# Kernel tuning notes

Measured on AMD Instinct MI355X. Metric: run time of the kernel, lower is better.

The kernel has to match this reference:

```python
"""Hybrid decoder block: parallel MLA + stick-breaking attention branches merged by learned
per-channel sigmoid gates (Griffin-style), followed by a SwiGLU FFN. Every sub-layer uses
pre-RMSNorm with adaLN shift/scale/gate from a per-sequence conditioning vector c.

Inputs:
  x          (BATCH, SEQ, D_MODEL) float32   residual stream
  c          (BATCH, D_MODEL)      float32   conditioning vector
  positions  (BATCH, SEQ)          int32     absolute positions (rotary key/query)
  per-layer weights stacked along a leading DEPTH axis.
Output:
  (BATCH, SEQ, D_MODEL)
"""
import jax, jax.numpy as jnp
from jax import lax
import numpy as np

D_MODEL = 2048
BATCH = 4
SEQ = 4096
DEPTH = 1

N_HEADS_MLA = 8
Q_LORA_RANK = 512
KV_LORA_RANK = 512
QK_NOPE_DIM = 128
QK_ROPE_DIM = 64
QK_HEAD_DIM = QK_NOPE_DIM + QK_ROPE_DIM
V_HEAD_DIM = 128
MLA_WIDTH = N_HEADS_MLA * V_HEAD_DIM
N_HEADS_SB = 8
SB_HEAD_DIM = 128
SB_WIDTH = N_HEADS_SB * SB_HEAD_DIM
D_FF = -(-8 * D_MODEL // (3 * 256)) * 256
D_IN = Q_LORA_RANK + KV_LORA_RANK + QK_ROPE_DIM + 3 * SB_WIDTH + 2 * D_MODEL
Q_BLOCK = 128
ROPE_THETA = 10000.0
EPS = 1e-6


def _rms(x, g):
    xf = x.astype(jnp.float32)
    y = xf * lax.rsqrt(jnp.mean(xf * xf, axis=-1, keepdims=True) + EPS)
    return (y * g.astype(jnp.float32)).astype(x.dtype)


def _rope(x, pos):
    half = x.shape[-1] // 2
    freqs = ROPE_THETA ** (-jnp.arange(half, dtype=jnp.float32) / half)
    ang = pos.astype(jnp.float32)[..., None] * freqs
    cos = jnp.cos(ang)[:, :, None, :]
    sin = jnp.sin(ang)[:, :, None, :]
    xf = x.astype(jnp.float32)
    x1, x2 = xf[..., :half], xf[..., half:]
    return jnp.concatenate([x1 * cos - x2 * sin, x1 * sin + x2 * cos], axis=-1).astype(x.dtype)


def _mla_attention(q, k, v):
    S = q.shape[2]
    scale = QK_HEAD_DIM ** -0.5
    outs = []
    for i in range(S // Q_BLOCK):
        end = (i + 1) * Q_BLOCK
        qb = q[:, :, i * Q_BLOCK:end]
        s = jnp.einsum('bhqd,bhkd->bhqk', qb, k[:, :, :end]).astype(jnp.float32) * scale
        qi = i * Q_BLOCK + jnp.arange(Q_BLOCK)
        ki = jnp.arange(end)
        s = jnp.where(ki[None, :] <= qi[:, None], s, -jnp.inf)
        p = jax.nn.softmax(s, axis=-1).astype(v.dtype)
        outs.append(jnp.einsum('bhqk,bhkd->bhqd', p, v[:, :, :end]))
    return jnp.concatenate(outs, axis=2)


def _stick_breaking(q, k, v):
    S = q.shape[2]
    scale = SB_HEAD_DIM ** -0.5
    outs = []
    for i in range(S // Q_BLOCK):
        end = (i + 1) * Q_BLOCK
        qb = q[:, :, i * Q_BLOCK:end]
        z = jnp.einsum('bhqd,bhkd->bhqk', qb, k[:, :, :end]).astype(jnp.float32) * scale
        qi = i * Q_BLOCK + jnp.arange(Q_BLOCK)
        ki = jnp.arange(end)
        mask = ki[None, :] < qi[:, None]
        log_beta = jax.nn.log_sigmoid(z)
        log_one_minus = jnp.where(mask, jax.nn.log_sigmoid(-z), 0.0)
        tail = lax.cumsum(log_one_minus, axis=3, reverse=True) - log_one_minus
        a = jnp.where(mask, jnp.exp(log_beta + tail), 0.0).astype(v.dtype)
        outs.append(jnp.einsum('bhqk,bhkd->bhqd', a, v[:, :, :end]))
    return jnp.concatenate(outs, axis=2)


def _layer(x, c_act, pos, w_ada, b_ada, g_norm1, g_norm2, w_in, g_q_latent, g_kv_latent,
           w_uq, w_ukv, g_q_head, g_k_head, w_proj_mla, w_proj_sb, w_out, w_ffn_in, w_ffn_out):
    B, S, _ = x.shape
    ada = (c_act @ w_ada + b_ada)[:, None, :]
    sh1, sc1, gt1, sh2, sc2, gt2 = jnp.split(ada, 6, axis=-1)

    h = _rms(x, g_norm1) * (1 + sc1) + sh1
    proj = h @ w_in
    offs = np.cumsum([Q_LORA_RANK, KV_LORA_RANK, QK_ROPE_DIM, SB_WIDTH, SB_WIDTH, SB_WIDTH, D_MODEL])
    c_q, c_kv, k_pe, q_sb, k_sb, v_sb, gl_a, gl_b = jnp.split(proj, [int(o) for o in offs], axis=-1)

    q = (_rms(c_q, g_q_latent) @ w_uq).reshape(B, S, N_HEADS_MLA, QK_HEAD_DIM)
    kv = (_rms(c_kv, g_kv_latent) @ w_ukv).reshape(B, S, N_HEADS_MLA, QK_NOPE_DIM + V_HEAD_DIM)
    k_nope, v = kv[..., :QK_NOPE_DIM], kv[..., QK_NOPE_DIM:]
    k_pe_h = jnp.broadcast_to(k_pe[:, :, None, :], (B, S, N_HEADS_MLA, QK_ROPE_DIM))
    k = jnp.concatenate([k_nope, k_pe_h], axis=-1)
    q = _rms(q, g_q_head)
    k = _rms(k, g_k_head)
    q = jnp.concatenate([q[..., :QK_NOPE_DIM], _rope(q[..., QK_NOPE_DIM:], pos)], axis=-1)
    k = jnp.concatenate([k[..., :QK_NOPE_DIM], _rope(k[..., QK_NOPE_DIM:], pos)], axis=-1)
    y_a = _mla_attention(q.transpose(0, 2, 1, 3), k.transpose(0, 2, 1, 3), v.transpose(0, 2, 1, 3))
    y_a = y_a.transpose(0, 2, 1, 3).reshape(B, S, MLA_WIDTH)

    to_heads = lambda t: t.reshape(B, S, N_HEADS_SB, SB_HEAD_DIM).transpose(0, 2, 1, 3)
    y_b = _stick_breaking(to_heads(q_sb), to_heads(k_sb), to_heads(v_sb))
    y_b = y_b.transpose(0, 2, 1, 3).reshape(B, S, SB_WIDTH)

    merged = jax.nn.sigmoid(gl_a) * (y_a @ w_proj_mla) + jax.nn.sigmoid(gl_b) * (y_b @ w_proj_sb)
    x = x + gt1 * (merged @ w_out)

    h2 = _rms(x, g_norm2) * (1 + sc2) + sh2
    gate, up = jnp.split(h2 @ w_ffn_in, 2, axis=-1)
    x = x + gt2 * ((jax.nn.silu(gate) * up) @ w_ffn_out)
    return x


def setup_inputs(seed: int = 0) -> dict:
    key = jax.random.key(seed)
    ks = jax.random.split(key, 24)
    f32 = jnp.float32

    def nrm(k, shape, fan_in):
        return jax.random.normal(k, shape, f32) * (fan_in ** -0.5)

    def gain(k, n):
        return 1.0 + 0.02 * jax.random.normal(k, (DEPTH, n), f32)

    x = jax.random.normal(ks[0], (BATCH, SEQ, D_MODEL), f32)
    c = jax.random.normal(ks[1], (BATCH, D_MODEL), f32)
    offset = jax.random.randint(ks[2], (BATCH, 1), 0, 1024, dtype=jnp.int32)
    positions = offset + jnp.arange(SEQ, dtype=jnp.int32)[None, :]
    return {
        "x": x,
        "c": c,
        "positions": positions,
        "w_ada": nrm(ks[3], (DEPTH, D_MODEL, 6 * D_MODEL), D_MODEL),
        "b_ada": 0.02 * jax.random.normal(ks[4], (DEPTH, 6 * D_MODEL), f32),
        "g_norm1": gain(ks[5], D_MODEL),
        "g_norm2": gain(ks[6], D_MODEL),
        "w_in": nrm(ks[7], (DEPTH, D_MODEL, D_IN), D_MODEL),
        "g_q_latent": gain(ks[8], Q_LORA_RANK),
        "g_kv_latent": gain(ks[9], KV_LORA_RANK),
        "w_uq": nrm(ks[10], (DEPTH, Q_LORA_RANK, N_HEADS_MLA * QK_HEAD_DIM), Q_LORA_RANK),
        "w_ukv": nrm(ks[11], (DEPTH, KV_LORA_RANK, N_HEADS_MLA * (QK_NOPE_DIM + V_HEAD_DIM)), KV_LORA_RANK),
        "g_q_head": gain(ks[12], QK_HEAD_DIM),
        "g_k_head": gain(ks[13], QK_HEAD_DIM),
        "w_proj_mla": nrm(ks[14], (DEPTH, MLA_WIDTH, D_MODEL), MLA_WIDTH),
        "w_proj_sb": nrm(ks[15], (DEPTH, SB_WIDTH, D_MODEL), SB_WIDTH),
        "w_out": nrm(ks[16], (DEPTH, D_MODEL, D_MODEL), D_MODEL),
        "w_ffn_in": nrm(ks[17], (DEPTH, D_MODEL, 2 * D_FF), D_MODEL),
        "w_ffn_out": nrm(ks[18], (DEPTH, D_FF, D_MODEL), D_FF),
    }


def reference(x, c, positions, w_ada, b_ada, g_norm1, g_norm2, w_in, g_q_latent, g_kv_latent,
              w_uq, w_ukv, g_q_head, g_k_head, w_proj_mla, w_proj_sb, w_out, w_ffn_in, w_ffn_out):
    c_act = jax.nn.silu(c)
    for l in range(DEPTH):
        x = _layer(x, c_act, positions, w_ada[l], b_ada[l], g_norm1[l], g_norm2[l], w_in[l],
                   g_q_latent[l], g_kv_latent[l], w_uq[l], w_ukv[l], g_q_head[l], g_k_head[l],
                   w_proj_mla[l], w_proj_sb[l], w_out[l], w_ffn_in[l], w_ffn_out[l])
    return x
```

## Files before the change

kernel.hip:

```cpp
#include <hip/hip_runtime.h>
#include <hip/hip_cooperative_groups.h>
#include <cstdio>
#include <cstdint>
namespace cg = cooperative_groups;

#define LAS __attribute__((address_space(3)))
typedef unsigned short bf16;
typedef short bf16x8 __attribute__((ext_vector_type(8)));
typedef short s16x4 __attribute__((ext_vector_type(4)));
typedef float f32x2 __attribute__((ext_vector_type(2)));
typedef float f32x4 __attribute__((ext_vector_type(4)));
typedef float f32x16 __attribute__((ext_vector_type(16)));
typedef unsigned u32x4 __attribute__((ext_vector_type(4)));
typedef unsigned u32x2 __attribute__((ext_vector_type(2)));
typedef __bf16 bf16x2_t __attribute__((ext_vector_type(2)));

constexpr int NB = 4, SEQ = 4096, T = NB * SEQ, DM = 2048;
constexpr int NH = 8, DQK = 192, DFF = 5632, DIN = 8256, PLD = 8448;
constexpr int C_KPE = 1024, C_SBQ = 1280, C_SBK = 2304, C_SBV = 3328, C_GA = 4352, C_GB = 6400;
constexpr int ADA_N = 6 * DM;
constexpr int NPART = 32;
constexpr float EPS = 1e-6f;
constexpr size_t MiB = 1u << 20;
constexpr size_t WS_ADA = 0;
constexpr size_t WS_WIN = 1 * MiB, WS_WUQ = 34 * MiB, WS_WUKV = 36 * MiB, WS_WPA = 38 * MiB, WS_WPB = 42 * MiB, WS_WOUT = 46 * MiB, WS_WFI = 54 * MiB, WS_WFO = 98 * MiB;
constexpr size_t WS_PROJ = 120 * MiB;
constexpr size_t WS_KVRAW = 384 * MiB;
constexpr size_t WS_Y = 448 * MiB;
constexpr size_t WS_END = 512 * MiB;
constexpr size_t DO_K = 48 * MiB;

__device__ const float ROPE_FREQ[32] = {1.0f, 0.7498942613601685f, 0.5623413324356079f, 0.4216965138912201f, 0.3162277638912201f, 0.23713737726211548f, 0.17782793939113617f, 0.133352130651474f,
    0.10000000149011612f, 0.07498941570520401f, 0.05623413249850273f, 0.04216965287923813f, 0.03162277489900589f, 0.023713737726211548f, 0.017782794311642647f, 0.01333521492779255f,
    0.009999999776482582f, 0.007498941849917173f, 0.005623413249850273f, 0.0042169648222625256f, 0.003162277629598975f, 0.00237137358635664f, 0.0017782794311642647f, 0.0013335214462131262f,
    0.0010000000474974513f, 0.0007498942431993783f, 0.000562341301701963f, 0.0004216965171508491f, 0.0003162277571391314f, 0.00023713737027719617f, 0.00017782794020604342f, 0.0001333521504420787f};

__device__ __forceinline__ unsigned cvt_pk(float lo, float hi) { f32x2 v = {lo, hi}; bf16x2_t b = __builtin_convertvector(v, bf16x2_t); return __builtin_bit_cast(unsigned, b); }
__device__ __forceinline__ float bf_lo(unsigned u) { return __uint_as_float(u << 16); }
__device__ __forceinline__ float bf_hi(unsigned u) { return __uint_as_float(u & 0xffff0000u); }
__device__ __forceinline__ float bf2f(bf16 b) { return __uint_as_float((unsigned)b << 16); }
__device__ __forceinline__ bf16 f2bf(float f) { return (bf16)(cvt_pk(f, 0.f) & 0xffffu); }
__device__ __forceinline__ float wave_sum(float v) {
#pragma unroll
    for (int o = 1; o < 64; o <<= 1) v += __shfl_xor(v, o);
    return v;
}
__device__ __forceinline__ float fast_sigmoid(float x) { return __builtin_amdgcn_rcpf(1.0f + __expf(-x)); }

namespace pg8 {
constexpr int BM = 256, BK = 64, HALF = 128, HTB = HALF * BK * 2, STAGE_BYTES = 8 * HTB, NXCD = 8, WGM = 8;
__host__ __device__ __forceinline__ int lds_byte(int r, int c) { const int st = (r >> 4) * 2 + (c >> 5), rr = r & 15, cc = c & 31, ob = rr * 64 + cc * 2; return st * 1024 + (ob ^ (((ob >> 9) & 1) << 5)); }
__host__ __device__ __forceinline__ void stage_rc(int b, int& R, int& C) { const int st = b / 1024, sb = b % 1024, swz = sb ^ (((sb >> 9) & 1) << 5); R = (st >> 1) * 16 + swz / 64; C = (st & 1) * 32 + (swz % 64) / 2; }
__host__ __device__ __forceinline__ int perm32(int rho) { const int n = rho >> 4, i = rho & 15; return 8 * (i >> 2) + 4 * n + (i & 3); }
struct Unit { int pm, pn; };
struct Gemm { const bf16* A; const bf16* Bt; int M, N, K, lda, ldb; };
struct StaticOrder {
    int nM, nN, nwg, G, c;
    __device__ void init(int M, int N, int G_, int c_) { nM = M / BM; nN = N / BM; nwg = nM * nN; G = G_; c = c_; }
    __device__ bool next(int i, Unit& u) const {
        const long L = (long)i * G + c; if (L >= nwg) return false;
        int wgid = (int)L; { const int q = nwg / NXCD, r = nwg % NXCD, xcd = wgid % NXCD, off = wgid / NXCD; wgid = (xcd < r ? xcd * (q + 1) : r * (q + 1) + (xcd - r) * q) + off; }
        const int nig = WGM * nN, gid = wgid / nig, fm = gid * WGM, gsz = (nM - fm) < WGM ? (nM - fm) : WGM;
        u.pm = fm + ((wgid % nig) % gsz); u.pn = (wgid % nig) / gsz; return true;
    }
};
typedef f32x4 Acc[2][2][4][2];

struct EpiBf16 {
    bf16* O; int ldc;
    __device__ __forceinline__ void operator()(const Acc& acc, const Unit& u, int wr, int wc, int fr, int fq) const {
        const int row0 = u.pm * BM + wr * 64 + fr, col0 = u.pn * BM + wc * 32 + 8 * fq;
#pragma unroll
        for (int ai = 0; ai < 2; ++ai)
#pragma unroll
            for (int m = 0; m < 4; ++m) { bf16* rowp = O + (size_t)(row0 + ai * HALF + m * 16) * ldc + col0;
#pragma unroll
                for (int bj = 0; bj < 2; ++bj) { const f32x4 v0 = acc[ai][bj][m][0], v1 = acc[ai][bj][m][1];
                    u32x4 w; w.x = cvt_pk(v0[0], v0[1]); w.y = cvt_pk(v0[2], v0[3]); w.z = cvt_pk(v1[0], v1[1]); w.w = cvt_pk(v1[2], v1[3]);
                    *(u32x4*)(rowp + bj * HALF) = w; } }
    }
};
template <bool ACCUM> struct EpiGate {
    bf16* O; int ldc; const bf16* gate; int ldg;
    __device__ __forceinline__ void operator()(const Acc& acc, const Unit& u, int wr, int wc, int fr, int fq) const {
        const int row0 = u.pm * BM + wr * 64 + fr, col0 = u.pn * BM + wc * 32 + 8 * fq;
#pragma unroll
        for (int ai = 0; ai < 2; ++ai)
#pragma unroll
            for (int m = 0; m < 4; ++m) { const size_t row = (size_t)(row0 + ai * HALF + m * 16);
#pragma unroll
                for (int bj = 0; bj < 2; ++bj) {
                    const u32x4 g = *(const u32x4*)(gate + row * ldg + col0 + bj * HALF);
                    const f32x4 v0 = acc[ai][bj][m][0], v1 = acc[ai][bj][m][1];
                    float r[8];
                    r[0] = v0[0] * fast_sigmoid(bf_lo(g.x)); r[1] = v0[1] * fast_sigmoid(bf_hi(g.x)); r[2] = v0[2] * fast_sigmoid(bf_lo(g.y)); r[3] = v0[3] * fast_sigmoid(bf_hi(g.y));
                    r[4] = v1[0] * fast_sigmoid(bf_lo(g.z)); r[5] = v1[1] * fast_sigmoid(bf_hi(g.z)); r[6] = v1[2] * fast_sigmoid(bf_lo(g.w)); r[7] = v1[3] * fast_sigmoid(bf_hi(g.w));
                    bf16* op = O + row * ldc + col0 + bj * HALF;
                    if (ACCUM) { const u32x4 o = *(const u32x4*)op;
                        r[0] += bf_lo(o.x); r[1] += bf_hi(o.x); r[2] += bf_lo(o.y); r[3] += bf_hi(o.y); r[4] += bf_lo(o.z); r[5] += bf_hi(o.z); r[6] += bf_lo(o.w); r[7] += bf_hi(o.w); }
                    u32x4 w; w.x = cvt_pk(r[0], r[1]); w.y = cvt_pk(r[2], r[3]); w.z = cvt_pk(r[4], r[5]); w.w = cvt_pk(r[6], r[7]);
                    *(u32x4*)op = w; } }
    }
};
struct EpiRes {
    const float* base; float* out; const float* gt; int gt_ld;
    __device__ __forceinline__ void operator()(const Acc& acc, const Unit& u, int wr, int wc, int fr, int fq) const {
        const int row0 = u.pm * BM + wr * 64 + fr, col0 = u.pn * BM + wc * 32 + 8 * fq;
        const float* gp = gt + (size_t)((u.pm * BM) / SEQ) * gt_ld + col0;
        f32x4 gv[2][2];
#pragma unroll
        for (int bj = 0; bj < 2; ++bj)
#pragma unroll
            for (int n = 0; n < 2; ++n) gv[bj][n] = *(const f32x4*)(gp + bj * HALF + 4 * n);
#pragma unroll
        for (int ai = 0; ai < 2; ++ai)
#pragma unroll
            for (int m = 0; m < 4; ++m) { const size_t off = (size_t)(row0 + ai * HALF + m * 16) * DM + col0;
#pragma unroll
                for (int bj = 0; bj < 2; ++bj)
#pragma unroll
                    for (int n = 0; n < 2; ++n) { const f32x4 b = *(const f32x4*)(base + off + bj * HALF + 4 * n);
                        *(f32x4*)(out + off + bj * HALF + 4 * n) = b + gv[bj][n] * acc[ai][bj][m][n]; } }
    }
};
struct EpiSwiglu {
    bf16* O; int ldc;
    __device__ __forceinline__ void operator()(const Acc& acc, const Unit& u, int wr, int wc, int fr, int fq) const {
        const int row0 = u.pm * BM + wr * 64 + fr, col0 = u.pn * HALF + wc * 32 + 8 * fq;
#pragma unroll
        for (int ai = 0; ai < 2; ++ai)
#pragma unroll
            for (int m = 0; m < 4; ++m) { float r[8];
#pragma unroll
                for (int n = 0; n < 2; ++n)
#pragma unroll
                    for (int e = 0; e < 4; ++e) { const float g = acc[ai][0][m][n][e], up = acc[ai][1][m][n][e]; r[4 * n + e] = g * fast_sigmoid(g) * up; }
                u32x4 w; w.x = cvt_pk(r[0], r[1]); w.y = cvt_pk(r[2], r[3]); w.z = cvt_pk(r[4], r[5]); w.w = cvt_pk(r[6], r[7]);
                *(u32x4*)(O + (size_t)(row0 + ai * HALF + m * 16) * ldc + col0) = w; }
    }
};

template <class Epi>
__device__ __forceinline__ void gemm_phase(LAS unsigned char* lds, const Gemm g, const StaticOrder& S, const Epi& E) {
    int tid = threadIdx.x;
    asm volatile("" : "+v"(tid));
    const int wid = __builtin_amdgcn_readfirstlane(tid >> 6), lane = tid & 63, wr = wid >> 2, wc = wid & 3, fr = lane & 15, fq = lane >> 4;
    const int K = g.K, nt = K / BK;
    unsigned voffA[2], voffB[2];
#pragma unroll
    for (int i = 0; i < 2; ++i) { int R, C; stage_rc(tid * 16 + i * 8192, R, C); const int Rb = (R & ~31) + perm32(R & 31);
        voffA[i] = (unsigned)(R * g.lda + C) * 2u; voffB[i] = (unsigned)(Rb * g.ldb + C) * 2u; }
    const size_t kstep = (size_t)(BK * 2);
    const size_t hstepA = (size_t)HALF * g.lda * 2, hstepB = (size_t)HALF * g.ldb * 2;
    const size_t tstepA = 2 * hstepA, tstepB = 2 * hstepB;
    const unsigned ldsw = (unsigned)wid * 1024u;
    const int aoff = lds_byte(wr * 64 + fr, fq * 8), boff = lds_byte(wc * 32 + fr, fq * 8);
#define PG8_SA(b, h) (((b) * 2 + (h)) * HTB)
#define PG8_SB(b, h) ((4 + (b) * 2 + (h)) * HTB)
#define PG8_STAGE(bufoff, gbase, voff) do { _Pragma("unroll") for (int _i = 0; _i < 2; ++_i) \
        __builtin_amdgcn_global_load_lds((const unsigned*)((const char*)(gbase) + (voff)[_i]), (LAS unsigned*)(lds + (bufoff) + ldsw + _i * 8192), 16, 0, 0); } while (0)
#define PG8_LDA(dst, b, h) do { _Pragma("unroll") for (int m = 0; m < 4; ++m) _Pragma("unroll") for (int k = 0; k < 2; ++k) dst[m][k] = *(const LAS bf16x8*)(lds + PG8_SA(b, h) + aoff + m * 2048 + k * 1024); } while (0)
#define PG8_LDB(dst, b, h) do { _Pragma("unroll") for (int n = 0; n < 2; ++n) _Pragma("unroll") for (int k = 0; k < 2; ++k) dst[n][k] = *(const LAS bf16x8*)(lds + PG8_SB(b, h) + boff + n * 2048 + k * 1024); } while (0)
#define PG8_MMA(ai, bj, At, Bt) do { __builtin_amdgcn_s_setprio(1); _Pragma("unroll") for (int m = 0; m < 4; ++m) _Pragma("unroll") for (int n = 0; n < 2; ++n) _Pragma("unroll") for (int k = 0; k < 2; ++k) \
        acc[ai][bj][m][n] = __builtin_amdgcn_mfma_f32_16x16x32_bf16(Bt[n][k], At[m][k], acc[ai][bj][m][n], 0, 0, 0); __builtin_amdgcn_s_setprio(0); } while (0)
#define PG8_WAIT_V(n) asm volatile("s_waitcnt vmcnt(" #n ")" ::: "memory")
#define PG8_WAIT_L(n) asm volatile("s_waitcnt lgkmcnt(" #n ")" ::: "memory")
#define PG8_BAR __builtin_amdgcn_s_barrier()
#define PG8_SCHED __builtin_amdgcn_sched_barrier(0)
    Unit cur, nxt; int ui = 0;
    if (!S.next(0, cur)) return;
    Acc acc;
#pragma unroll
    for (int a = 0; a < 2; ++a)
#pragma unroll
        for (int b = 0; b < 2; ++b)
#pragma unroll
            for (int m = 0; m < 4; ++m)
#pragma unroll
                for (int n = 0; n < 2; ++n) acc[a][b][m][n] = (f32x4){0.f, 0.f, 0.f, 0.f};
    bf16x8 At[4][2], B0[2][2], B1[2][2];
    const char* cA = (const char*)g.A + (size_t)cur.pm * tstepA; const char* cB = (const char*)g.Bt + (size_t)cur.pn * tstepB;
    PG8_STAGE(PG8_SB(0, 0), cB, voffB); PG8_STAGE(PG8_SB(0, 1), cB + hstepB, voffB); PG8_STAGE(PG8_SA(0, 0), cA, voffA); PG8_STAGE(PG8_SA(0, 1), cA + hstepA, voffA);
    if (wr == 1) PG8_BAR;
    PG8_WAIT_V(2); PG8_BAR;
    PG8_STAGE(PG8_SB(1, 0), cB + kstep, voffB); PG8_STAGE(PG8_SA(1, 0), cA + kstep, voffA); PG8_STAGE(PG8_SB(1, 1), cB + hstepB + kstep, voffB);
    PG8_WAIT_V(6); PG8_BAR;
    for (;;) {
        const bool has_next = S.next(ui + 1, nxt);
        const char* nA = has_next ? (const char*)g.A + (size_t)nxt.pm * tstepA : cA; const char* nB = has_next ? (const char*)g.Bt + (size_t)nxt.pn * tstepB : cB;
        for (int t = 0; t < nt; t += 2) {
            const bool last = (t == nt - 2);
            const char* a1 = cA + (size_t)(t + 1) * kstep;
            const char* a2 = last ? nA : cA + (size_t)(t + 2) * kstep; const char* b2 = last ? nB : cB + (size_t)(t + 2) * kstep;
            const char* a3 = a2 + kstep; const char* b3 = b2 + kstep;
            PG8_LDB(B0, 0, 0); PG8_LDB(B1, 0, 1); PG8_SCHED; PG8_LDA(At, 0, 0); PG8_STAGE(PG8_SA(1, 1), a1 + hstepA, voffA);
            PG8_WAIT_V(8); PG8_WAIT_L(0); PG8_BAR; PG8_MMA(0, 0, At, B0); PG8_MMA(0, 1, At, B1); PG8_BAR; PG8_SCHED;
            PG8_LDA(At, 0, 1); PG8_STAGE(PG8_SB(0, 0), b2, voffB); PG8_STAGE(PG8_SB(0, 1), b2 + hstepB, voffB); PG8_STAGE(PG8_SA(0, 0), a2, voffA);
            PG8_WAIT_V(8); PG8_WAIT_L(0); PG8_BAR; PG8_MMA(1, 0, At, B0); PG8_MMA(1, 1, At, B1); PG8_BAR; PG8_SCHED;
            PG8_LDB(B0, 1, 0); PG8_LDB(B1, 1, 1); PG8_SCHED; PG8_LDA(At, 1, 0); PG8_STAGE(PG8_SA(0, 1), a2 + hstepA, voffA);
            PG8_WAIT_V(8); PG8_WAIT_L(0); PG8_BAR; PG8_MMA(0, 0, At, B0); PG8_MMA(0, 1, At, B1); PG8_BAR; PG8_SCHED;
            PG8_LDA(At, 1, 1); PG8_STAGE(PG8_SB(1, 0), b3, voffB); PG8_STAGE(PG8_SB(1, 1), b3 + hstepB, voffB); PG8_STAGE(PG8_SA(1, 0), a3, voffA);
            PG8_WAIT_V(8); PG8_WAIT_L(0); PG8_BAR; PG8_MMA(1, 0, At, B0); PG8_MMA(1, 1, At, B1); PG8_BAR; PG8_SCHED;
        }
        if (wr == 0) PG8_BAR;
        E(acc, cur, wr, wc, fr, fq);
        if (!has_next) break;
#pragma unroll
        for (int a = 0; a < 2; ++a)
#pragma unroll
            for (int b = 0; b < 2; ++b)
#pragma unroll
                for (int m = 0; m < 4; ++m)
#pragma unroll
                    for (int n = 0; n < 2; ++n) acc[a][b][m][n] = (f32x4){0.f, 0.f, 0.f, 0.f};
        cur = nxt; cA = nA; cB = nB; ++ui;
        if (wr == 1) PG8_BAR;
    }
    PG8_WAIT_V(0);
    PG8_BAR;
#undef PG8_SA
#undef PG8_SB
#undef PG8_STAGE
#undef PG8_LDA
#undef PG8_LDB
#undef PG8_MMA
#undef PG8_WAIT_V
#undef PG8_WAIT_L
#undef PG8_BAR
#undef PG8_SCHED
}
}

__device__ __forceinline__ int crow(int r, int hi) { return (r & 3) + 8 * (r >> 2) + 4 * hi; }
__device__ __forceinline__ s16x4 vtr(const LAS unsigned char* p) { typedef short v4i16_t __attribute__((ext_vector_type(4)));
    return __builtin_bit_cast(s16x4, __builtin_amdgcn_ds_read_tr16_b64_v4i16((LAS v4i16_t*)p)); }
constexpr int AT_K0 = 0, AT_K1 = 25600, AT_V0 = 51200, AT_V1 = 71680, AT_VROW = 320, AT_CNT = 92160;

template <bool SBK>
__device__ __forceinline__ void attn_unit(LAS unsigned char* lds, const bf16* __restrict__ Qp, int ldq, const bf16* __restrict__ Kp, int ldk,
                                          const bf16* __restrict__ Vp, int ldv, bf16* __restrict__ Op, int ldo, int q0, int tid, int wave, int lane) {
    constexpr int DK = SBK ? 128 : 192, NST = DK / 16, KROW = DK * 2 + 16, KCH = DK / 8, NKI = (64 * KCH) / 512;
    asm volatile("" : "+v"(tid), "+v"(lane));
    const int ql = lane & 31, hi = lane >> 5, qw0 = q0 + 32 * wave, myq = qw0 + ql;
    const int nt = (q0 + 256) / 64;
    bf16x8 qf[NST];
    { const bf16* qrow = Qp + (size_t)myq * ldq + 8 * hi;
#pragma unroll
      for (int st = 0; st < NST; ++st) qf[st] = *(const bf16x8*)(qrow + 16 * st); }
    unsigned kgo[NKI], kls[NKI], vgo[2], vls[2];
#pragma unroll
    for (int i = 0; i < NKI; ++i) { const int c = tid + 512 * i, row = c / KCH, cc = c % KCH; kgo[i] = (unsigned)(row * ldk + cc * 8); kls[i] = (unsigned)(row * KROW + cc * 16); }
#pragma unroll
    for (int i = 0; i < 2; ++i) { const int c = tid + 512 * i, row = c >> 4, cc = c & 15; vgo[i] = (unsigned)(row * ldv + cc * 8); vls[i] = (unsigned)(row * AT_VROW + cc * 16); }
    u32x4 kr[NKI], vr[2];
#define AT_LOAD(j) do { const bf16* kp_ = Kp + (size_t)(64 * (j)) * ldk; const bf16* vp_ = Vp + (size_t)(64 * (j)) * ldv; \
        _Pragma("unroll") for (int i = 0; i < NKI; ++i) kr[i] = *(const u32x4*)(kp_ + kgo[i]); \
        _Pragma("unroll") for (int i = 0; i < 2; ++i) vr[i] = *(const u32x4*)(vp_ + vgo[i]); } while (0)
#define AT_STORE(b) do { LAS unsigned char* kb_ = lds + ((b) ? AT_K1 : AT_K0); LAS unsigned char* vb_ = lds + ((b) ? AT_V1 : AT_V0); \
        _Pragma("unroll") for (int i = 0; i < NKI; ++i) *(LAS u32x4*)(kb_ + kls[i]) = kr[i]; \
        _Pragma("unroll") for (int i = 0; i < 2; ++i) *(LAS u32x4*)(vb_ + vls[i]) = vr[i]; } while (0)
    f32x16 o[4];
#pragma unroll
    for (int d = 0; d < 4; ++d)
#pragma unroll
        for (int i = 0; i < 16; ++i) o[d][i] = 0.f;
    float m_run = -INFINITY, l_run = 0.f, carry = 0.f;
    const float qk_scale = SBK ? 0.08838834764831845f : 0.07216878364870323f;
    const float c2 = qk_scale * 1.4426950408889634f;
    const unsigned koff = (unsigned)(ql * KROW + hi * 16);
    const unsigned voff = (unsigned)((4 * hi + ((lane >> 2) & 3)) * AT_VROW + (16 * ((lane >> 4) & 1) + 4 * (lane & 3)) * 2);

    LAS unsigned* dcnt = (LAS unsigned*)(lds + AT_CNT);
    bool wdone = false;
    if (SBK && tid == 0) { dcnt[0] = 0u; dcnt[1] = 0u; dcnt[2] = 0u; }
    __syncthreads();
    { const int j0 = SBK ? nt - 1 : 0; AT_LOAD(j0); AT_STORE(0); }
    __syncthreads();
#pragma unroll 1
    for (int jj = 0; jj < nt; ++jj) {
        const int j = SBK ? nt - 1 - jj : jj, k0 = 64 * j, b = jj & 1;
        const bool more = (jj + 1 < nt);
        if (more) { const int jn = SBK ? j - 1 : j + 1; AT_LOAD(jn); }
        const bool active = SBK ? (k0 < qw0 + 31 && !wdone) : (k0 <= qw0 + 31);
        if (active) {
            const LAS unsigned char* kb = lds + (b ? AT_K1 : AT_K0) + koff;
            f32x16 s0, s1;
#pragma unroll
            for (int i = 0; i < 16; ++i) { s0[i] = 0.f; s1[i] = 0.f; }
#pragma unroll
            for (int st = 0; st < NST; ++st) {
                const bf16x8 a0 = *(const LAS bf16x8*)(kb + st * 32), a1 = *(const LAS bf16x8*)(kb + 32 * KROW + st * 32);
                s0 = __builtin_amdgcn_mfma_f32_32x32x16_bf16(a0, qf[st], s0, 0, 0, 0);
                s1 = __builtin_amdgcn_mfma_f32_32x32x16_bf16(a1, qf[st], s1, 0, 0, 0);
                if ((st & 3) == 3) __builtin_amdgcn_sched_barrier(0);
            }
            if (!SBK) {
                const bool need_mask = (k0 + 63 > qw0);
                if (need_mask) {
#pragma unroll
                    for (int i = 0; i < 16; ++i) { const int key = k0 + crow(i, hi); if (key > myq) s0[i] = -INFINITY; if (key + 32 > myq) s1[i] = -INFINITY; }
                }
                float mx = s0[0];
#pragma unroll
                for (int i = 1; i < 16; ++i) mx = fmaxf(mx, s0[i]);
#pragma unroll
                for (int i = 0; i < 16; ++i) mx = fmaxf(mx, s1[i]);
                mx = fmaxf(mx, __shfl_xor(mx, 32));
                const float m_new = fmaxf(m_run, mx);
                const float alpha = __builtin_amdgcn_exp2f((m_run - m_new) * c2);
                m_run = m_new;
                const float mc = m_new * c2;
                float ls = 0.f;
#pragma unroll
                for (int i = 0; i < 16; ++i) { s0[i] = __builtin_amdgcn_exp2f(s0[i] * c2 - mc); ls += s0[i]; }
#pragma unroll
                for (int i = 0; i < 16; ++i) { s1[i] = __builtin_amdgcn_exp2f(s1[i] * c2 - mc); ls += s1[i]; }
                l_run = l_run * alpha + ls;
#pragma unroll
                for (int d = 0; d < 4; ++d)
#pragma unroll
                    for (int i = 0; i < 16; ++i) o[d][i] *= alpha;
            } else {
                const bool need_mask = (k0 + 63 >= qw0);
                float lomv[32], own[8], par[8];
#pragma unroll
                for (int sub = 0; sub < 2; ++sub)
#pragma unroll
                    for (int i = 0; i < 16; ++i) {
                        const float z = (sub ? s1[i] : s0[i]) * qk_scale;
                        const float e = __builtin_amdgcn_exp2f(-fabsf(z) * 1.4426950408889634f);
                        float lom = -(fmaxf(z, 0.f) + __builtin_amdgcn_logf(1.0f + e) * 0.6931471805599453f);
                        float lb = z + lom;
                        if (need_mask) { const int key = k0 + 32 * sub + crow(i, hi); if (key >= myq) { lom = 0.f; lb = -INFINITY; } }
                        lomv[16 * sub + i] = lom;
                        if (sub) s1[i] = lb; else s0[i] = lb;
                    }
#pragma unroll
                for (int m = 0; m < 8; ++m) { own[m] = (lomv[4 * m] + lomv[4 * m + 1]) + (lomv[4 * m + 2] + lomv[4 * m + 3]); par[m] = __shfl_xor(own[m], 32); }
                float Tm = 0.f;
#pragma unroll
                for (int m = 7; m >= 0; --m) {
                    float run = Tm + carry + (hi == 0 ? par[m] : 0.f);
#pragma unroll
                    for (int r = 3; r >= 0; --r) {
                        const int idx = 4 * m + r;
                        const float lb = (idx >= 16) ? s1[idx - 16] : s0[idx];
                        const float a = __builtin_amdgcn_exp2f((lb + run) * 1.4426950408889634f);
                        if (idx >= 16) s1[idx - 16] = a; else s0[idx] = a;
                        run += lomv[idx];
                    }
                    Tm += own[m] + par[m];
                }
                carry += Tm;
            }
            unsigned pk[16];
#pragma unroll
            for (int js = 0; js < 2; ++js)
#pragma unroll
                for (int w = 0; w < 4; ++w) { pk[4 * js + w] = cvt_pk(s0[8 * js + 2 * w], s0[8 * js + 2 * w + 1]); pk[8 + 4 * js + w] = cvt_pk(s1[8 * js + 2 * w], s1[8 * js + 2 * w + 1]); }
            const LAS unsigned char* vb = lds + (b ? AT_V1 : AT_V0) + voff;
#pragma unroll
            for (int dt = 0; dt < 4; ++dt) {
                __builtin_amdgcn_sched_barrier(0);
#pragma unroll
                for (int ks = 0; ks < 4; ++ks) {
                    const s16x4 lo = vtr(vb + (16 * ks) * AT_VROW + dt * 64), h4 = vtr(vb + (16 * ks + 8) * AT_VROW + dt * 64);
                    const bf16x8 A = (bf16x8){lo[0], lo[1], lo[2], lo[3], h4[0], h4[1], h4[2], h4[3]};
                    const u32x4 pw = (u32x4){pk[4 * ks], pk[4 * ks + 1], pk[4 * ks + 2], pk[4 * ks + 3]};
                    o[dt] = __builtin_amdgcn_mfma_f32_32x32x16_bf16(A, __builtin_bit_cast(bf16x8, pw), o[dt], 0, 0, 0);
                }
            }
        }
        if (SBK) {
            if (!wdone && k0 < qw0 + 31) wdone = __all(carry < -104.0f);
            if (wdone && lane == 0) __hip_atomic_fetch_add(dcnt + (jj % 3), 1u, __ATOMIC_RELAXED, __HIP_MEMORY_SCOPE_WORKGROUP);
        }
        if (more) AT_STORE(b ^ 1);
        __syncthreads();
        if (SBK) {
            if (tid == 0) dcnt[(jj + 2) % 3] = 0u;
            if (dcnt[jj % 3] == 8u) break;
        }
    }
#undef AT_LOAD
#undef AT_STORE
    float inv = 1.0f;
    if (!SBK) { const float lt = l_run + __shfl_xor(l_run, 32); inv = 1.0f / lt; }
    bf16* orow = Op + (size_t)myq * ldo + 4 * hi;
#pragma unroll
    for (int dt = 0; dt < 4; ++dt)
#pragma unroll
        for (int gi = 0; gi < 4; ++gi) {
            u32x2 w; w.x = cvt_pk(o[dt][4 * gi] * inv, o[dt][4 * gi + 1] * inv); w.y = cvt_pk(o[dt][4 * gi + 2] * inv, o[dt][4 * gi + 3] * inv);
            *(u32x2*)(orow + 32 * dt + 8 * gi) = w;
        }
}

struct Args {
    const float *x, *c; const int* pos; const float *w_ada, *b_ada, *g1, *g2, *w_in, *g_ql, *g_kvl, *w_uq, *w_ukv, *g_qh, *g_kh, *w_pa, *w_pb, *w_out, *w_fi, *w_fo;
    float* out; unsigned char* ws;
};

__device__ __forceinline__ void transpose_item(const float* __restrict__ W, int K, int N, bf16* __restrict__ WT, int k0, int n0, int dest_row0, const float* __restrict__ kgain, LAS float* scr, int lane) {
#pragma unroll 8
    for (int i = 0; i < 32; ++i) { const int kk = 2 * i + (lane >> 5); float v = W[(size_t)(k0 + kk) * N + n0 + (lane & 31)]; if (kgain) v *= kgain[k0 + kk]; scr[kk * 33 + (lane & 31)] = v; }
    asm volatile("s_waitcnt lgkmcnt(0)" ::: "memory");
    const int c = lane & 7;
#pragma unroll
    for (int j = 0; j < 4; ++j) { const int n = (lane >> 3) + 8 * j; const LAS float* s = scr + (8 * c) * 33 + n;
        u32x4 o; o.x = cvt_pk(s[0 * 33], s[1 * 33]); o.y = cvt_pk(s[2 * 33], s[3 * 33]); o.z = cvt_pk(s[4 * 33], s[5 * 33]); o.w = cvt_pk(s[6 * 33], s[7 * 33]);
        *(u32x4*)(WT + (size_t)(dest_row0 + n) * K + k0 + 8 * c) = o; }
    asm volatile("s_waitcnt lgkmcnt(0)" ::: "memory");
}

__device__ __forceinline__ void p0_prologue(const Args& a, LAS unsigned char* lds, int gw, int NGW, int wave, int lane) {
    unsigned char* ws = a.ws;
    float* part = (float*)(ws + WS_KVRAW);
    for (int it = gw; it < 48 * NPART; it += NGW) {
        const int cgp = it % 48, kc = it / 48;
        float sv[4];
#pragma unroll
        for (int b = 0; b < 4; ++b) { const float cv = a.c[b * DM + kc * 64 + lane]; sv[b] = cv * fast_sigmoid(cv); }
        f32x4 acc[4];
#pragma unroll
        for (int b = 0; b < 4; ++b) acc[b] = (f32x4){0.f, 0.f, 0.f, 0.f};
        const float* wp = a.w_ada + (size_t)(kc * 64) * ADA_N + cgp * 256 + lane * 4;
#pragma unroll 8
        for (int kk = 0; kk < 64; ++kk) {
            const f32x4 w = *(const f32x4*)(wp + (size_t)kk * ADA_N);
#pragma unroll
            for (int b = 0; b < 4; ++b) { const float s = __uint_as_float(__builtin_amdgcn_readlane(__float_as_uint(sv[b]), kk)); acc[b] += w * s; }
        }
#pragma unroll
        for (int b = 0; b < 4; ++b) *(f32x4*)(part + (size_t)(kc * 4 + b) * ADA_N + cgp * 256 + lane * 4) = acc[b];
    }
    LAS float* scr = (LAS float*)(lds + wave * 8704);
    bf16* Win = (bf16*)(ws + WS_WIN); bf16* Wuq = (bf16*)(ws + WS_WUQ); bf16* Wukv = (bf16*)(ws + WS_WUKV); bf16* Wpa = (bf16*)(ws + WS_WPA); bf16* Wpb = (bf16*)(ws + WS_WPB);
    bf16* Wout = (bf16*)(ws + WS_WOUT); bf16* Wfi = (bf16*)(ws + WS_WFI); bf16* Wfo = (bf16*)(ws + WS_WFO);
    constexpr int I_IN = (DM / 64) * (DIN / 32), I_UQ = (512 / 64) * (1536 / 32), I_UKV = (512 / 64) * (2048 / 32), I_P = (1024 / 64) * (DM / 32), I_OUT = (DM / 64) * (DM / 32),
                  I_FI = (DM / 64) * (2 * DFF / 32), I_FO = (DFF / 64) * (DM / 32);
    constexpr int NITEMS = I_IN + I_UQ + I_UKV + 2 * I_P + I_OUT + I_FI + I_FO;
    for (int it = gw; it < NITEMS; it += NGW) {
        int r = it;
        if (r < I_FI) { const int nblk = 2 * DFF / 32, kb = r / nblk, nb = r % nblk; const int n0 = 32 * nb; const int jn = n0 < DFF ? n0 : n0 - DFF;
            const int dest = 256 * (jn / 128) + (jn % 128) + (n0 < DFF ? 0 : 128);
            transpose_item(a.w_fi, DM, 2 * DFF, Wfi, 64 * kb, n0, dest, nullptr, scr, lane); continue; } r -= I_FI;
        if (r < I_IN) { const int nblk = DIN / 32, kb = r / nblk, nb = r % nblk; const int n0 = 32 * nb; const int dest = n0 < 1088 ? n0 : n0 + 192;
            transpose_item(a.w_in, DM, DIN, Win, 64 * kb, n0, dest, nullptr, scr, lane); continue; } r -= I_IN;
        if (r < I_FO) { const int nblk = DM / 32, kb = r / nblk, nb = r % nblk; transpose_item(a.w_fo, DFF, DM, Wfo, 64 * kb, 32 * nb, 32 * nb, nullptr, scr, lane); continue; } r -= I_FO;
        if (r < I_OUT) { const int nblk = DM / 32, kb = r / nblk, nb = r % nblk; transpose_item(a.w_out, DM, DM, Wout, 64 * kb, 32 * nb, 32 * nb, nullptr, scr, lane); continue; } r -= I_OUT;
        if (r < I_P) { const int nblk = DM / 32, kb = r / nblk, nb = r % nblk; transpose_item(a.w_pa, 1024, DM, Wpa, 64 * kb, 32 * nb, 32 * nb, nullptr, scr, lane); continue; } r -= I_P;
        if (r < I_P) { const int nblk = DM / 32, kb = r / nblk, nb = r % nblk; transpose_item(a.w_pb, 1024, DM, Wpb, 64 * kb, 32 * nb, 32 * nb, nullptr, scr, lane); continue; } r -= I_P;
        if (r < I_UQ) { const int nblk = 1536 / 32, kb = r / nblk, nb = r % nblk; transpose_item(a.w_uq, 512, 1536, Wuq, 64 * kb, 32 * nb, 32 * nb, a.g_ql, scr, lane); continue; } r -= I_UQ;
        { const int nblk = 2048 / 32, kb = r / nblk, nb = r % nblk; transpose_item(a.w_ukv, 512, 2048, Wukv, 64 * kb, 32 * nb, 32 * nb, a.g_kvl, scr, lane); }
    }
    for (int p = gw * 64 + lane; p < 192 * DM / 8; p += NGW * 64) *(u32x4*)(Win + (size_t)1088 * DM + (size_t)p * 8) = (u32x4){0u, 0u, 0u, 0u};
}

__device__ __forceinline__ void norm_rows(const float* __restrict__ src, bf16* __restrict__ dst, const LAS float* scale, const LAS float* shift, int row0, int wave, int lane) {
#pragma unroll 1
    for (int r = 0; r < 8; ++r) {
        const int row = row0 + wave * 8 + r;
        const f32x4* xr = (const f32x4*)(src + (size_t)row * DM) + lane;
        f32x4 v[8]; float ss = 0.f;
#pragma unroll
        for (int j = 0; j < 8; ++j) { v[j] = xr[64 * j]; ss += (v[j].x * v[j].x + v[j].y * v[j].y) + (v[j].z * v[j].z + v[j].w * v[j].w); }
        const float rstd = 1.0f / sqrtf(wave_sum(ss) * (1.0f / DM) + EPS);
        u32x2* orow = (u32x2*)(dst + (size_t)row * DM) + lane;
#pragma unroll
        for (int j = 0; j < 8; ++j) { const int col = 4 * (64 * j + lane); const f32x4 sc = *(const LAS f32x4*)(scale + col), sh = *(const LAS f32x4*)(shift + col);
            const f32x4 y = v[j] * rstd * sc + sh; u32x2 w; w.x = cvt_pk(y.x, y.y); w.y = cvt_pk(y.z, y.w); orow[64 * j] = w; }
    }
}

__global__ void __launch_bounds__(512, 2) fwd_megakernel(Args a) {
    extern __shared__ __attribute__((aligned(16))) unsigned char lds_raw[];
    LAS unsigned char* lds = (LAS unsigned char*)lds_raw;
    cg::grid_group grid = cg::this_grid();
    const int tid = threadIdx.x, lane = tid & 63, wave = __builtin_amdgcn_readfirstlane(tid >> 6);
    const int G = gridDim.x, bx = blockIdx.x;
    const int vcu = (G % 8 == 0) ? (bx % 8) * (G / 8) + bx / 8 : bx;
    const int gw = vcu * 8 + wave, NGW = G * 8;
    unsigned char* ws = a.ws;
    float* ada = (float*)(ws + WS_ADA);
    float* part = (float*)(ws + WS_KVRAW);
    bf16* Win = (bf16*)(ws + WS_WIN); bf16* Wuq = (bf16*)(ws + WS_WUQ); bf16* Wukv = (bf16*)(ws + WS_WUKV); bf16* Wpa = (bf16*)(ws + WS_WPA); bf16* Wpb = (bf16*)(ws + WS_WPB);
    bf16* Wout = (bf16*)(ws + WS_WOUT); bf16* Wfi = (bf16*)(ws + WS_WFI); bf16* Wfo = (bf16*)(ws + WS_WFO);
    bf16* proj = (bf16*)(ws + WS_PROJ); bf16* act = (bf16*)(ws + WS_PROJ);
    bf16* kvraw = (bf16*)(ws + WS_KVRAW); bf16* merged = (bf16*)(ws + WS_KVRAW);
    bf16* ybuf = (bf16*)(ws + WS_Y); bf16* h2 = (bf16*)(ws + WS_Y);
    bf16* hbuf = (bf16*)a.out; bf16* qbuf = (bf16*)a.out; bf16* kbuf = (bf16*)((unsigned char*)a.out + DO_K);
    LAS float* tscale = (LAS float*)lds; LAS float* tshift = (LAS float*)(lds + 8192);

    p0_prologue(a, lds, gw, NGW, wave, lane);
    grid.sync();

    for (int e = bx * 512 + tid; e < NB * ADA_N; e += G * 512) { const int b = e / ADA_N, n = e % ADA_N; float v = a.b_ada[n];
        for (int p = 0; p < NPART; ++p) v += part[(size_t)(p * 4 + b) * ADA_N + n];
        ada[e] = v; }
    for (int ch = bx; ch < T / 64; ch += G) {
        const int b = (ch * 64) / SEQ;
        __syncthreads();
        for (int d = tid; d < DM; d += 512) { float sh = a.b_ada[d], sc = a.b_ada[DM + d];
            for (int p = 0; p < NPART; ++p) { sh += part[(size_t)(p * 4 + b) * ADA_N + d]; sc += part[(size_t)(p * 4 + b) * ADA_N + DM + d]; }
            tscale[d] = a.g1[d] * (1.0f + sc); tshift[d] = sh; }
        __syncthreads();
        norm_rows(a.x, hbuf, tscale, tshift, ch * 64, wave, lane);
    }
    grid.sync();

    { pg8::Gemm g{hbuf, Win, T, PLD, DM, DM, DM}; pg8::StaticOrder S; S.init(T, PLD, G, bx); pg8::EpiBf16 E{proj, PLD}; pg8::gemm_phase(lds, g, S, E); }
    grid.sync();

    { pg8::Gemm g{proj, Wuq, T, 1536, 512, PLD, 512}; pg8::StaticOrder S; S.init(T, 1536, G, bx); pg8::EpiBf16 E{qbuf, 1536}; pg8::gemm_phase(lds, g, S, E); }
    { pg8::Gemm g{proj + 512, Wukv, T, 2048, 512, PLD, 512}; pg8::StaticOrder S; S.init(T, 2048, G, bx); pg8::EpiBf16 E{kvraw, 2048}; pg8::gemm_phase(lds, g, S, E); }
    grid.sync();

    for (int t = gw; t < T; t += NGW) {
        const bf16* prow = proj + (size_t)t * PLD;
        float aq, akv;
        { const u32x4 u = *(const u32x4*)(prow + lane * 8); float s = bf_lo(u.x) * bf_lo(u.x) + bf_hi(u.x) * bf_hi(u.x) + bf_lo(u.y) * bf_lo(u.y) + bf_hi(u.y) * bf_hi(u.y)
              + bf_lo(u.z) * bf_lo(u.z) + bf_hi(u.z) * bf_hi(u.z) + bf_lo(u.w) * bf_lo(u.w) + bf_hi(u.w) * bf_hi(u.w);
          aq = 1.0f / sqrtf(wave_sum(s) * (1.0f / 512.0f) + EPS); }
        { const u32x4 u = *(const u32x4*)(prow + 512 + lane * 8); float s = bf_lo(u.x) * bf_lo(u.x) + bf_hi(u.x) * bf_hi(u.x) + bf_lo(u.y) * bf_lo(u.y) + bf_hi(u.y) * bf_hi(u.y)
              + bf_lo(u.z) * bf_lo(u.z) + bf_hi(u.z) * bf_hi(u.z) + bf_lo(u.w) * bf_lo(u.w) + bf_hi(u.w) * bf_hi(u.w);
          akv = 1.0f / sqrtf(wave_sum(s) * (1.0f / 512.0f) + EPS); }
        const float kpe = bf2f(prow[C_KPE + lane]);
        const float ang = (float)a.pos[t] * ROPE_FREQ[lane & 31];
        double rev = (double)ang * 0.15915494309189535; rev -= __builtin_rint(rev);
        const float sn = __builtin_amdgcn_sinf((float)rev), cs = __builtin_amdgcn_cosf((float)rev);
        const float gq0 = a.g_qh[lane], gq1 = a.g_qh[64 + lane], gq2 = a.g_qh[128 + lane];
        const float gk0 = a.g_kh[lane], gk1 = a.g_kh[64 + lane], gk2 = a.g_kh[128 + lane];
        bf16* qrow = qbuf + (size_t)t * 1536; bf16* krow = kbuf + (size_t)t * 1536; bf16* kvrow = kvraw + (size_t)t * 2048;
#pragma unroll 2
        for (int h = 0; h < NH; ++h) {
            { bf16* qh = qrow + h * DQK;
              const float e0 = bf2f(qh[lane]) * aq, e1 = bf2f(qh[64 + lane]) * aq, e2 = bf2f(qh[128 + lane]) * aq;
              const float rstd = 1.0f / sqrtf(wave_sum(e0 * e0 + e1 * e1 + e2 * e2) * (1.0f / DQK) + EPS);
              const float f2 = e2 * rstd * gq2, pf = __shfl_xor(f2, 32);
              const float rot = lane < 32 ? f2 * cs - pf * sn : pf * sn + f2 * cs;
              qh[lane] = f2bf(e0 * rstd * gq0); qh[64 + lane] = f2bf(e1 * rstd * gq1); qh[128 + lane] = f2bf(rot); }
            { const bf16* kn = kvrow + h * 256; bf16* kh = krow + h * DQK;
              const float e0 = bf2f(kn[lane]) * akv, e1 = bf2f(kn[64 + lane]) * akv, e2 = kpe;
              const float rstd = 1.0f / sqrtf(wave_sum(e0 * e0 + e1 * e1 + e2 * e2) * (1.0f / DQK) + EPS);
              const float f2 = e2 * rstd * gk2, pf = __shfl_xor(f2, 32);
              const float rot = lane < 32 ? f2 * cs - pf * sn : pf * sn + f2 * cs;
              kh[lane] = f2bf(e0 * rstd * gk0); kh[64 + lane] = f2bf(e1 * rstd * gk1); kh[128 + lane] = f2bf(rot); }
            { unsigned* vp = (unsigned*)(kvrow + h * 256 + 128) + lane; const unsigned u = *vp; *vp = cvt_pk(bf_lo(u) * akv, bf_hi(u) * akv); }
        }
    }
    grid.sync();

    for (int su = vcu; su < 256; su += G) {
        const int bh = su >> 3, p = su & 7, b = bh >> 3, h = bh & 7;
        const size_t r0 = (size_t)b * SEQ;
#pragma unroll 1
        for (int half = 0; half < 2; ++half) {
            const int qb = half ? 15 - p : p;
            attn_unit<false>(lds, qbuf + r0 * 1536 + h * DQK, 1536, kbuf + r0 * 1536 + h * DQK, 1536, kvraw + r0 * 2048 + h * 256 + 128, 2048, ybuf + r0 * DM + h * 128, DM, qb * 256, tid, wave, lane);
            attn_unit<true>(lds, proj + r0 * PLD + C_SBQ + h * 128, PLD, proj + r0 * PLD + C_SBK + h * 128, PLD, proj + r0 * PLD + C_SBV + h * 128, PLD, ybuf + r0 * DM + 1024 + h * 128, DM, qb * 256, tid, wave, lane);
        }
    }
    grid.sync();

    { pg8::Gemm g{ybuf, Wpa, T, DM, 1024, DM, 1024}; pg8::StaticOrder S; S.init(T, DM, G, bx); pg8::EpiGate<false> E{merged, DM, proj + C_GA, PLD}; pg8::gemm_phase(lds, g, S, E); }
    { pg8::Gemm g{ybuf + 1024, Wpb, T, DM, 1024, DM, 1024}; pg8::StaticOrder S; S.init(T, DM, G, bx); pg8::EpiGate<true> E{merged, DM, proj + C_GB, PLD}; pg8::gemm_phase(lds, g, S, E); }
    grid.sync();

    { pg8::Gemm g{merged, Wout, T, DM, DM, DM, DM}; pg8::StaticOrder S; S.init(T, DM, G, bx); pg8::EpiRes E{a.x, a.out, ada + 2 * DM, ADA_N}; pg8::gemm_phase(lds, g, S, E); }
    grid.sync();

    for (int ch = bx; ch < T / 64; ch += G) {
        const int b = (ch * 64) / SEQ;
        __syncthreads();
        for (int d = tid; d < DM; d += 512) { tscale[d] = a.g2[d] * (1.0f + ada[b * ADA_N + 4 * DM + d]); tshift[d] = ada[b * ADA_N + 3 * DM + d]; }
        __syncthreads();
        norm_rows(a.out, h2, tscale, tshift, ch * 64, wave, lane);
    }
    grid.sync();

    { pg8::Gemm g{h2, Wfi, T, 2 * DFF, DM, DM, DM}; pg8::StaticOrder S; S.init(T, 2 * DFF, G, bx); pg8::EpiSwiglu E{act, DFF}; pg8::gemm_phase(lds, g, S, E); }
    grid.sync();

    { pg8::Gemm g{act, Wfo, T, DM, DFF, DFF, DFF}; pg8::StaticOrder S; S.init(T, DM, G, bx); pg8::EpiRes E{a.out, a.out, ada + 5 * DM, ADA_N}; pg8::gemm_phase(lds, g, S, E); }
}

constexpr int LDS_BYTES = 147456;
extern "C" void kernel_launch(void* const* d_in, const int* in_sizes, int n_in, void* d_out, int out_size, void* d_ws, size_t ws_size, hipStream_t stream) {
    static int grid = 0;
    if (grid == 0) {
        if (n_in != 19 || out_size != T * DM || ws_size < WS_END) { fprintf(stderr, "kernel_launch: unexpected problem (n_in %d out %d ws %zu)\n", n_in, out_size, ws_size); grid = -1; return; }
        int dev = 0, cus = 0, per_cu = 0;
        hipGetDevice(&dev); hipDeviceGetAttribute(&cus, hipDeviceAttributeMultiprocessorCount, dev);
        if (hipFuncSetAttribute((const void*)fwd_megakernel, hipFuncAttributeMaxDynamicSharedMemorySize, LDS_BYTES) != hipSuccess) { fprintf(stderr, "kernel_launch: hipFuncSetAttribute failed\n"); grid = -1; return; }
        if (hipOccupancyMaxActiveBlocksPerMultiprocessor(&per_cu, (const void*)fwd_megakernel, 512, LDS_BYTES) != hipSuccess || per_cu < 1) { fprintf(stderr, "kernel_launch: occupancy query failed (%d)\n", per_cu); per_cu = 1; }
        (void)hipGetLastError();
        grid = cus * (per_cu > 1 ? 1 : per_cu);
    }
    if (grid < 0) return;
    Args a{};
    a.x = (const float*)d_in[0]; a.c = (const float*)d_in[1]; a.pos = (const int*)d_in[2]; a.w_ada = (const float*)d_in[3]; a.b_ada = (const float*)d_in[4];
    a.g1 = (const float*)d_in[5]; a.g2 = (const float*)d_in[6]; a.w_in = (const float*)d_in[7]; a.g_ql = (const float*)d_in[8]; a.g_kvl = (const float*)d_in[9];
    a.w_uq = (const float*)d_in[10]; a.w_ukv = (const float*)d_in[11]; a.g_qh = (const float*)d_in[12]; a.g_kh = (const float*)d_in[13]; a.w_pa = (const float*)d_in[14];
    a.w_pb = (const float*)d_in[15]; a.w_out = (const float*)d_in[16]; a.w_fi = (const float*)d_in[17]; a.w_fo = (const float*)d_in[18];
    a.out = (float*)d_out; a.ws = (unsigned char*)d_ws;
    void* args[] = {&a};
    hipError_t e = hipLaunchCooperativeKernel((const void*)fwd_megakernel, dim3(grid), dim3(512), args, LDS_BYTES, stream);
    if (e != hipSuccess) fprintf(stderr, "kernel_launch: cooperative launch failed: %s (grid %d)\n", hipGetErrorString(e), grid);
}
```

Baseline: 2.551 ms.

## Replace cooperative grid.sync with hierarchical per-XCD atomic barrier

Adds a two-level software grid barrier: blocks first arrive on a counter for their own XCD, then one block per XCD arrives on a top-level counter, and the release is broadcast back through per-XCD generation words. All grid.sync calls after the prologue use this barrier. It is meant to reduce cross-die atomic traffic and barrier latency across the many phases of the megakernel. In exchange it adds a memset of the barrier area before each launch, spin loops with timeout escapes that could let blocks proceed unsynchronised, and relies on hand-placed fences for memory ordering.

```diff
diff --git a/kernel.hip b/kernel.hip
--- a/kernel.hip
+++ b/kernel.hip
@@ -22,6 +22,8 @@
 constexpr int NPART = 32;
 constexpr float EPS = 1e-6f;
 constexpr size_t MiB = 1u << 20;
+constexpr size_t WS_BAR = 512 * 1024;
+constexpr int LDS_MISC = 131072 + 512;
 constexpr size_t WS_ADA = 0;
 constexpr size_t WS_WIN = 1 * MiB, WS_WUQ = 34 * MiB, WS_WUKV = 36 * MiB, WS_WPA = 38 * MiB, WS_WPB = 42 * MiB, WS_WOUT = 46 * MiB, WS_WFI = 54 * MiB, WS_WFO = 98 * MiB;
 constexpr size_t WS_PROJ = 120 * MiB;
@@ -473,6 +475,67 @@
     }
 }
 
+#define XB_TMO      128
+#define XB_XCNT(j)  (256  + 64 * (j))
+#define XB_XSUB(j)  (1280 + 64 * (j))
+#define XB_XGEN(j)  (2304 + 64 * (j))
+#define XB_TOP      3328
+#define XB_TOPGEN   3392
+#define XCD_BAR_WORDS 3456
+#define XB_SPIN_CAP (1u << 20)
+__device__ __forceinline__ unsigned xb_ld(unsigned* p)              { return __hip_atomic_load(p, __ATOMIC_RELAXED, __HIP_MEMORY_SCOPE_AGENT); }
+__device__ __forceinline__ unsigned xb_add(unsigned* p, unsigned v) { return __hip_atomic_fetch_add(p, v, __ATOMIC_RELAXED, __HIP_MEMORY_SCOPE_AGENT); }
+__device__ __forceinline__ unsigned xb_xcc_id() { return (unsigned)__builtin_amdgcn_s_getreg((3 << 11) | 20) & 0xFu; }
+#define XB_SPIN(cond, bar) do { unsigned _sp = 0; while (cond) { __builtin_amdgcn_s_sleep(1); \
+    if ((++_sp & 255u) == 0u) { if (xb_ld(&(bar)[XB_TMO])) break; if (_sp > XB_SPIN_CAP) { atomicAdd(&(bar)[XB_TMO], 1u); break; } } } } while (0)
+struct XcdBarrier { unsigned* bar; unsigned x; volatile LAS unsigned* st; };
+__device__ __forceinline__ XcdBarrier xcd_barrier_post(unsigned* bar, volatile LAS unsigned* st) {
+    XcdBarrier b; b.bar = bar; b.x = xb_xcc_id(); b.st = st;
+    if (threadIdx.x == 0) (void)xb_add(&bar[XB_XCNT(b.x)], 1u);
+    return b;
+}
+__device__ __forceinline__ void xcd_barrier_complete(unsigned* bar, unsigned x, unsigned& nloc, unsigned& nx) {
+    const unsigned G = gridDim.x * gridDim.y * gridDim.z;
+    unsigned sum, cnt, mine, sp = 0u;
+    for (;;) {
+        sum = 0u; cnt = 0u; mine = 0u;
+#pragma unroll
+        for (unsigned j = 0; j < 16; ++j) { const unsigned c = xb_ld(&bar[XB_XCNT(j)]); sum += c; cnt += (c > 0u) ? 1u : 0u; mine = (j == x) ? c : mine; }
+        if (sum == G) break;
+        __builtin_amdgcn_s_sleep(1);
+        if ((++sp & 255u) == 0u) { if (xb_ld(&bar[XB_TMO])) break; if (sp > XB_SPIN_CAP) { atomicAdd(&bar[XB_TMO], 1u); break; } }
+    }
+    nloc = mine > 0u ? mine : 1u; nx = cnt > 0u ? cnt : 1u;
+}
+__device__ __forceinline__ void xcd_barrier(const XcdBarrier& b) {
+    asm volatile("s_waitcnt vmcnt(0)" ::: "memory");
+    __syncthreads();
+    if (threadIdx.x == 0) {
+        unsigned* bar = b.bar;
+        __builtin_amdgcn_s_waitcnt(0);
+        unsigned nloc = b.st[0], nx = b.st[1];
+        if (nloc == 0u) { xcd_barrier_complete(bar, b.x, nloc, nx); b.st[0] = nloc; b.st[1] = nx; }
+        const unsigned old = xb_add(&bar[XB_XSUB(b.x)], 1u);
+        const unsigned gen = old / nloc;
+        if (old + 1u == (gen + 1u) * nloc) {
+            __builtin_amdgcn_fence(__ATOMIC_RELEASE, "agent");
+            asm volatile("s_waitcnt vmcnt(0)" ::: "memory");
+            const unsigned og = xb_add(&bar[XB_TOP], 1u);
+            const unsigned tg = og / nx;
+            if (og + 1u == (tg + 1u) * nx) xb_add(&bar[XB_TOPGEN], 1u);
+            else XB_SPIN(xb_ld(&bar[XB_TOPGEN]) == tg, bar);
+            __builtin_amdgcn_fence(__ATOMIC_ACQUIRE, "agent");
+            xb_add(&bar[XB_XGEN(b.x)], 1u);
+            asm volatile("s_waitcnt vmcnt(0)" ::: "memory");
+        } else {
+            XB_SPIN(xb_ld(&bar[XB_XGEN(b.x)]) == gen, bar);
+            __builtin_amdgcn_fence(__ATOMIC_ACQUIRE, "agent");
+            asm volatile("s_waitcnt vmcnt(0)" ::: "memory");
+        }
+    }
+    __syncthreads();
+}
+
 __global__ void __launch_bounds__(512, 2) fwd_megakernel(Args a) {
     extern __shared__ __attribute__((aligned(16))) unsigned char lds_raw[];
     LAS unsigned char* lds = (LAS unsigned char*)lds_raw;
@@ -491,6 +554,11 @@
     bf16* ybuf = (bf16*)(ws + WS_Y); bf16* h2 = (bf16*)(ws + WS_Y);
     bf16* hbuf = (bf16*)a.out; bf16* qbuf = (bf16*)a.out; bf16* kbuf = (bf16*)((unsigned char*)a.out + DO_K);
     LAS float* tscale = (LAS float*)lds; LAS float* tshift = (LAS float*)(lds + 8192);
+    volatile LAS unsigned* bst = (volatile LAS unsigned*)(lds + LDS_MISC);
+    if (tid == 0) { bst[0] = 0u; bst[1] = 0u; }
+    __syncthreads();
+    const XcdBarrier xbar = xcd_barrier_post((unsigned*)(ws + WS_BAR), bst);
+#define GRID_BAR() xcd_barrier(xbar)
 
     p0_prologue(a, lds, gw, NGW, wave, lane);
     grid.sync();
@@ -507,14 +575,14 @@
         __syncthreads();
         norm_rows(a.x, hbuf, tscale, tshift, ch * 64, wave, lane);
     }
-    grid.sync();
+    GRID_BAR();
 
     { pg8::Gemm g{hbuf, Win, T, PLD, DM, DM, DM}; pg8::StaticOrder S; S.init(T, PLD, G, bx); pg8::EpiBf16 E{proj, PLD}; pg8::gemm_phase(lds, g, S, E); }
-    grid.sync();
+    GRID_BAR();
 
     { pg8::Gemm g{proj, Wuq, T, 1536, 512, PLD, 512}; pg8::StaticOrder S; S.init(T, 1536, G, bx); pg8::EpiBf16 E{qbuf, 1536}; pg8::gemm_phase(lds, g, S, E); }
     { pg8::Gemm g{proj + 512, Wukv, T, 2048, 512, PLD, 512}; pg8::StaticOrder S; S.init(T, 2048, G, bx); pg8::EpiBf16 E{kvraw, 2048}; pg8::gemm_phase(lds, g, S, E); }
-    grid.sync();
+    GRID_BAR();
 
     for (int t = gw; t < T; t += NGW) {
         const bf16* prow = proj + (size_t)t * PLD;
@@ -549,7 +617,7 @@
             { unsigned* vp = (unsigned*)(kvrow + h * 256 + 128) + lane; const unsigned u = *vp; *vp = cvt_pk(bf_lo(u) * akv, bf_hi(u) * akv); }
         }
     }
-    grid.sync();
+    GRID_BAR();
 
     for (int su = vcu; su < 256; su += G) {
         const int bh = su >> 3, p = su & 7, b = bh >> 3, h = bh & 7;
@@ -561,14 +629,14 @@
             attn_unit<true>(lds, proj + r0 * PLD + C_SBQ + h * 128, PLD, proj + r0 * PLD + C_SBK + h * 128, PLD, proj + r0 * PLD + C_SBV + h * 128, PLD, ybuf + r0 * DM + 1024 + h * 128, DM, qb * 256, tid, wave, lane);
         }
     }
-    grid.sync();
+    GRID_BAR();
 
     { pg8::Gemm g{ybuf, Wpa, T, DM, 1024, DM, 1024}; pg8::StaticOrder S; S.init(T, DM, G, bx); pg8::EpiGate<false> E{merged, DM, proj + C_GA, PLD}; pg8::gemm_phase(lds, g, S, E); }
     { pg8::Gemm g{ybuf + 1024, Wpb, T, DM, 1024, DM, 1024}; pg8::StaticOrder S; S.init(T, DM, G, bx); pg8::EpiGate<true> E{merged, DM, proj + C_GB, PLD}; pg8::gemm_phase(lds, g, S, E); }
-    grid.sync();
+    GRID_BAR();
 
     { pg8::Gemm g{merged, Wout, T, DM, DM, DM, DM}; pg8::StaticOrder S; S.init(T, DM, G, bx); pg8::EpiRes E{a.x, a.out, ada + 2 * DM, ADA_N}; pg8::gemm_phase(lds, g, S, E); }
-    grid.sync();
+    GRID_BAR();
 
     for (int ch = bx; ch < T / 64; ch += G) {
         const int b = (ch * 64) / SEQ;
@@ -577,10 +645,10 @@
         __syncthreads();
         norm_rows(a.out, h2, tscale, tshift, ch * 64, wave, lane);
     }
-    grid.sync();
+    GRID_BAR();
 
     { pg8::Gemm g{h2, Wfi, T, 2 * DFF, DM, DM, DM}; pg8::StaticOrder S; S.init(T, 2 * DFF, G, bx); pg8::EpiSwiglu E{act, DFF}; pg8::gemm_phase(lds, g, S, E); }
-    grid.sync();
+    GRID_BAR();
 
     { pg8::Gemm g{act, Wfo, T, DM, DFF, DFF, DFF}; pg8::StaticOrder S; S.init(T, DM, G, bx); pg8::EpiRes E{a.out, a.out, ada + 5 * DM, ADA_N}; pg8::gemm_phase(lds, g, S, E); }
 }
@@ -604,6 +672,7 @@
     a.w_uq = (const float*)d_in[10]; a.w_ukv = (const float*)d_in[11]; a.g_qh = (const float*)d_in[12]; a.g_kh = (const float*)d_in[13]; a.w_pa = (const float*)d_in[14];
     a.w_pb = (const float*)d_in[15]; a.w_out = (const float*)d_in[16]; a.w_fi = (const float*)d_in[17]; a.w_fo = (const float*)d_in[18];
     a.out = (float*)d_out; a.ws = (unsigned char*)d_ws;
+    if (hipMemsetAsync((char*)d_ws + WS_BAR, 0, 16384, stream) != hipSuccess) { fprintf(stderr, "kernel_launch: memset failed\n"); return; }
     void* args[] = {&a};
     hipError_t e = hipLaunchCooperativeKernel((const void*)fwd_megakernel, dim3(grid), dim3(512), args, LDS_BYTES, stream);
     if (e != hipSuccess) fprintf(stderr, "kernel_launch: cooperative launch failed: %s (grid %d)\n", hipGetErrorString(e), grid);
```

Measured after the change: 2.371 ms. -7.1%, faster.
